# Kernel optimization log

Hardware: AMD Instinct MI355X
Metric: run time of the kernel (lower is better)

## Reference

```python
import math
import jax
import jax.numpy as jnp
from jax import lax
import numpy as np


D_MODEL = 2048
BATCH = 4
SEQ = 4096
DEPTH = 2

GRID_W = 64
CTX_LEN = 256
EPS = 1e-6
N_AB = (DEPTH + 1) // 2
N_CD = DEPTH // 2
D_FF = 4 * D_MODEL

RWKV_HEADS = 16
RWKV_HD = 64
RWKV_W = RWKV_HEADS * RWKV_HD
DECAY_LORA = 96
AAA_LORA = 96
GATE_LORA = 256
RWKV_COLS = 3 * RWKV_W + DECAY_LORA + AAA_LORA + GATE_LORA
GN_EPS = 64e-5

S5_W = 1024
S5_P = 16
S5_G = S5_W // S5_P
S5_N = 64
AB_IN = RWKV_COLS + S5_W
AB_MIX = RWKV_W + S5_W

SSD_HEADS = 32
SSD_HD = 64
SSD_W = SSD_HEADS * SSD_HD
SSD_GROUPS = 4
SSD_N = 128
SSD_CHUNK = 128
CONV_W = 5
XBC_W = SSD_W + 2 * SSD_GROUPS * SSD_N

ATT_HEADS = 16
KV_HEADS = 4
ATT_HD = 64
ATT_Q_W = ATT_HEADS * ATT_HD
ATT_KV_W = KV_HEADS * ATT_HD
WINDOW = 128
ATT_BLOCK = 128
ROPE_BASE = 10000.0

CD_IN = SSD_W + XBC_W + 2 * SSD_HEADS + ATT_Q_W + 2 * ATT_KV_W
CD_MIX = SSD_W + ATT_Q_W


def rmsnorm(x, g):
    xf = x.astype(jnp.float32)
    xf = xf * lax.rsqrt(jnp.mean(xf * xf, axis=-1, keepdims=True) + EPS)
    return xf.astype(x.dtype) * g


def modulate(h, shift, scale):
    return h * (1 + scale) + shift


def squared_relu_mlp(h, w1, w2):
    return jnp.square(jax.nn.relu(h @ w1)) @ w2


def token_shift(h, mu):
    prev = jnp.pad(h[:, :-1], ((0, 0), (1, 0), (0, 0)))
    nxt = jnp.pad(h[:, 1:], ((0, 0), (0, 1), (0, 0)))
    return h + mu[0] * (prev - h) + mu[1] * (nxt - h)


def dwconv_centred(h, w, b):
    pad = w.shape[0] // 2
    y = lax.conv_general_dilated(h, w[:, None, :], window_strides=(1,), padding=((pad, pad),),
                                 dimension_numbers=('NWC', 'WIO', 'NWC'), feature_group_count=h.shape[-1])
    return y + b


def rwkv7_scan(S0, r, w, k, v, kk, a, reverse):
    def step(S, inp):
        r_t, w_t, k_t, v_t, kk_t, a_t = inp
        s_kk = jnp.einsum('bhvk,bhk->bhv', S, kk_t)
        S = (S * w_t[:, :, None, :] - s_kk[..., None] * (kk_t * a_t)[:, :, None, :]
             + v_t[..., None] * k_t[:, :, None, :])
        return S, jnp.einsum('bhvk,bhk->bhv', S, r_t)
    xs = tuple(jnp.moveaxis(t, 1, 0) for t in (r, w, k, v, kk, a))
    S_fin, ys = lax.scan(step, S0, xs, reverse=reverse)
    return S_fin, jnp.moveaxis(ys, 0, 1)


def rwkv7_mix(p, S0, w0, w_up, a0, a_up, g_up, k_k, k_a, r_k, ln_g, ln_b):
    Bsz, L, _ = p.shape
    W = RWKV_W
    r, k, v, xw, xa, xg = jnp.split(p, [W, 2 * W, 3 * W, 3 * W + DECAY_LORA, 3 * W + DECAY_LORA + AAA_LORA], axis=-1)
    heads = lambda t: t.reshape(Bsz, L, RWKV_HEADS, RWKV_HD)
    g = jax.nn.sigmoid(xg) @ g_up
    kk = heads(k * k_k).astype(jnp.float32)
    kk = (kk / jnp.maximum(jnp.sqrt(jnp.sum(kk * kk, axis=-1, keepdims=True)), 1e-12)).astype(p.dtype)
    rh, vh = heads(r), heads(v)
    y = jnp.zeros_like(rh)
    bonus = jnp.zeros_like(rh)
    finals = []
    for d in range(2):
        w_log = -jax.nn.softplus(-(w0[d] + jnp.tanh(xw) @ w_up[d])) - 0.5
        decay = jnp.exp(-jnp.exp(w_log))
        a = jax.nn.sigmoid(a0[d] + xa @ a_up[d])
        kd = heads(k * (1 + (a - 1) * k_a))
        S_fin, yd = rwkv7_scan(S0[d], rh, heads(decay), kd, vh, kk, heads(a), reverse=(d == 1))
        y = y + yd
        bonus = bonus + jnp.sum(rh * kd * r_k, axis=-1, keepdims=True) * vh
        finals.append(S_fin)
    yf = y.astype(jnp.float32)
    mean = jnp.mean(yf, axis=-1, keepdims=True)
    var = jnp.mean(jnp.square(yf - mean), axis=-1, keepdims=True)
    yn = ((yf - mean) * lax.rsqrt(var + GN_EPS)).astype(p.dtype).reshape(Bsz, L, W)
    out = (yn * ln_g + ln_b + bonus.reshape(Bsz, L, W)) * g
    return out, (finals[0], finals[1])


def _cplx_combine(e1, e2):
    a1r, a1i, b1r, b1i = e1
    a2r, a2i, b2r, b2i = e2
    return (a2r * a1r - a2i * a1i, a2r * a1i + a2i * a1r,
            a2r * b1r - a2i * b1i + b2r, a2r * b1i + a2i * b1r + b2i)


def s5_scan(ug, A_re, A_im, log_dt, B_re, B_im, h0, reverse):
    lam_re = jnp.minimum(A_re, -1e-4)
    dt = jnp.exp(log_dt)[:, None]
    mag = jnp.exp(lam_re * dt)
    ab_re, ab_im = mag * jnp.cos(A_im * dt), mag * jnp.sin(A_im * dt)
    den = lam_re * lam_re + A_im * A_im
    f_re = ((ab_re - 1) * lam_re + ab_im * A_im) / den
    f_im = (ab_im * lam_re - (ab_re - 1) * A_im) / den
    bb_re = f_re[..., None] * B_re - f_im[..., None] * B_im
    bb_im = f_re[..., None] * B_im + f_im[..., None] * B_re
    if reverse:
        ug = jnp.flip(ug, 1)
    bu_re = jnp.einsum('blgp,gnp->blgn', ug, bb_re)
    bu_im = jnp.einsum('blgp,gnp->blgn', ug, bb_im)
    h0_re, h0_im = h0
    bu_re = bu_re.at[:, 0].add(ab_re * h0_re - ab_im * h0_im)
    bu_im = bu_im.at[:, 0].add(ab_re * h0_im + ab_im * h0_re)
    a_re = jnp.broadcast_to(ab_re, bu_re.shape)
    a_im = jnp.broadcast_to(ab_im, bu_im.shape)
    _, _, h_re, h_im = lax.associative_scan(_cplx_combine, (a_re, a_im, bu_re, bu_im), axis=1)
    final = (h_re[:, -1], h_im[:, -1])
    if reverse:
        h_re, h_im = jnp.flip(h_re, 1), jnp.flip(h_im, 1)
    return h_re, h_im, final


def s5_mix(u, h0, A_re, A_im, log_dt, B_re, B_im, C_re, C_im, D_skip, glu_w, glu_b):
    Bsz, L, _ = u.shape
    ug = u.reshape(Bsz, L, S5_G, S5_P)
    y = D_skip * u
    finals = []
    for d in range(2):
        h_re, h_im, fin = s5_scan(ug, A_re[d], A_im[d], log_dt[d], B_re[d], B_im[d], h0[d], reverse=(d == 1))
        yd = jnp.einsum('blgn,gpn->blgp', h_re, C_re[d]) - jnp.einsum('blgn,gpn->blgp', h_im, C_im[d])
        y = y + yd.reshape(Bsz, L, S5_W)
        finals.append(fin)
    y = jax.nn.gelu(y)
    y = y * jax.nn.sigmoid(y @ glu_w + glu_b)
    return y, (finals[0], finals[1])


def ssd_chunked(x, dt, A, Bm, Cm, h0):
    Bsz, L, H, P = x.shape
    G, N = Bm.shape[2], Bm.shape[3]
    R = H // G
    Q = SSD_CHUNK
    nc = L // Q
    xc = x.reshape(Bsz, nc, Q, G, R, P)
    dtc = dt.reshape(Bsz, nc, Q, G, R)
    Bc = Bm.reshape(Bsz, nc, Q, G, N)
    Cc = Cm.reshape(Bsz, nc, Q, G, N)
    A_cum = jnp.cumsum(dtc * A.reshape(G, R), axis=2)
    lower = jnp.tril(jnp.ones((Q, Q), dtype=bool))
    seg = A_cum[:, :, :, None] - A_cum[:, :, None, :]
    decay_ls = jnp.exp(jnp.where(lower[None, None, :, :, None, None], seg, -jnp.inf))
    cb = jnp.einsum('bclgn,bcsgn->bclsg', Cc, Bc)
    w_ls = cb[..., None] * decay_ls * dtc[:, :, None]
    y_diag = jnp.einsum('bclsgr,bcsgrp->bclgrp', w_ls, xc)
    to_end = jnp.exp(A_cum[:, :, -1:] - A_cum) * dtc
    states = jnp.einsum('bcsgn,bcsgr,bcsgrp->bcgrpn', Bc, to_end, xc)
    chunk_decay = jnp.exp(A_cum[:, :, -1])

    def step(h, inp):
        st, dec = inp
        return h * dec[..., None, None] + st, h

    h_fin, h_in = lax.scan(step, h0.reshape(Bsz, G, R, P, N),
                           (jnp.moveaxis(states, 1, 0), jnp.moveaxis(chunk_decay, 1, 0)))
    h_in = jnp.moveaxis(h_in, 0, 1)
    y_off = jnp.einsum('bclgn,bcgrpn,bclgr->bclgrp', Cc, h_in, jnp.exp(A_cum))
    return (y_diag + y_off).reshape(Bsz, L, H, P), h_fin.reshape(Bsz, H, P, N)


def ssd_mix(z, xbc, dt_raw, h0f, h0b, conv_w, conv_b, A_log, dt_bias, D_skip, norm_g):
    Bsz, L, _ = z.shape
    xbc = jax.nn.silu(dwconv_centred(xbc, conv_w, conv_b))
    xs, Bm, Cm = jnp.split(xbc, [SSD_W, SSD_W + SSD_GROUPS * SSD_N], axis=-1)
    xh = xs.reshape(Bsz, L, SSD_HEADS, SSD_HD)
    Bm = Bm.reshape(Bsz, L, SSD_GROUPS, SSD_N)
    Cm = Cm.reshape(Bsz, L, SSD_GROUPS, SSD_N)
    dt = jax.nn.softplus(dt_raw.reshape(Bsz, L, 2, SSD_HEADS) + dt_bias)
    A = -jnp.exp(A_log)
    flip = lambda t: jnp.flip(t, 1)
    y_f, hf = ssd_chunked(xh, dt[:, :, 0], A[0], Bm, Cm, h0f)
    y_b, hb = ssd_chunked(flip(xh), flip(dt[:, :, 1]), A[1], flip(Bm), flip(Cm), h0b)
    y = y_f + flip(y_b) + D_skip[:, None] * xh
    y = y.reshape(Bsz, L, SSD_W) * jax.nn.silu(z)
    yg = y.reshape(Bsz, L, SSD_GROUPS, SSD_W // SSD_GROUPS).astype(jnp.float32)
    yg = yg * lax.rsqrt(jnp.mean(yg * yg, axis=-1, keepdims=True) + EPS)
    return yg.reshape(Bsz, L, SSD_W).astype(z.dtype) * norm_g, hf, hb


def axial_rope_tables(rows):
    nf = ATT_HD // 4
    inv_freq = ROPE_BASE ** (-jnp.arange(nf, dtype=jnp.float32) / nf)
    row_id = jnp.repeat(jnp.arange(rows, dtype=jnp.float32), GRID_W)
    col_id = jnp.tile(jnp.arange(GRID_W, dtype=jnp.float32), rows)
    ang = jnp.stack([row_id[:, None] * inv_freq, col_id[:, None] * inv_freq], axis=1)
    return jnp.cos(ang), jnp.sin(ang)


def apply_rope(x, cos, sin):
    Bsz, L, H, D = x.shape
    xr = x.reshape(Bsz, L, H, 2, 2, D // 4)
    x1, x2 = xr[..., 0, :], xr[..., 1, :]
    c = cos[None, :, None].astype(x.dtype)
    s = sin[None, :, None].astype(x.dtype)
# ... rest of the reference not shown
```

## Files before the change

kernel.hip:

```cpp
#include <hip/hip_runtime.h>
#include <hip/hip_cooperative_groups.h>
#include <cstdio>
namespace cg = cooperative_groups;

typedef unsigned short u16;
using bf16x8 = __attribute__((ext_vector_type(8))) short;
using f32x4 = __attribute__((ext_vector_type(4))) float;
#define DEVI __device__ __forceinline__

constexpr int NB = 4, SEQ = 4096, CL = 256, LT = SEQ + CL, T = NB * LT, D = 2048, DFF = 8192;
constexpr int AB_IN = 4544, AB_INP = 4608, CD_IN = 6720, CD_INP = 6912;
constexpr int NTH = 512, NWV = 8;
constexpr int RCOLS = 3520;

constexpr size_t al256(size_t x) { return (x + 255) & ~(size_t)255; }
constexpr size_t OFF_MOD = 0;
constexpr size_t OFF_CX = al256(OFF_MOD + 2 * 5 * 12288 * 4);
constexpr size_t OFF_RK = al256(OFF_CX + (size_t)NB * CL * D * 4);
constexpr size_t OFF_DT = al256(OFF_RK + (size_t)2 * T * 16 * 4);
constexpr size_t OFF_S5E = al256(OFF_DT + (size_t)2 * T * 32 * 4);
constexpr size_t OFF_W16 = al256(OFF_S5E + (size_t)NB * 64 * 2 * 68 * 128 * 4);
constexpr size_t W_W1 = 0, W_W2 = 33554432, W_L = 67108864;
constexpr size_t W0_IN = W_L, W0_OUT = W0_IN + (size_t)AB_INP * D * 2, W0_LORA = W0_OUT + (size_t)D * D * 2,
                 W0_GLU = W0_LORA + (size_t)5120 * 512 * 2;
// ... 762 lines not shown
        buf[(1 * 8 + tt) * 64 + lane] = decay;
        buf[(2 * 8 + tt) * 64 + lane] = kd;
        buf[(3 * 8 + tt) * 64 + lane] = kk;
        buf[(4 * 8 + tt) * 64 + lane] = kk * a;
        buf[(5 * 8 + tt) * 64 + lane] = v;
      }
    };
    auto bulk = [&](int ch) {
#pragma unroll
      for (int i = 0; i < 2; ++i) {
        const int tt = sw * 2 + i;
        const float4* yp = (const float4*)(ybuf + ((((ch & 1) * 8 + tt) * 32 + (lane >> 1)) * 8) * 2);
        float4 q0 = yp[0], q1 = yp[1], q2 = yp[2], q3 = yp[3];
        float ya = (q0.x + q0.z) + (q1.x + q1.z) + (q2.x + q2.z) + (q3.x + q3.z);
        float yb = (q0.y + q0.w) + (q1.y + q1.w) + (q2.y + q2.w) + (q3.y + q3.w);
        int row = b * LT + dirpos(d, ch * 8 + tt);
        YR[(size_t)row * 1024 + h * 64 + lane] = f2bf((lane & 1) ? yb : ya);
      }
    };
    load_raw(0, R0);
    process(0, R0, bufs);
    load_raw(1, R1);
    load_raw(2, R2);
    load_raw(3, R3);
    load_raw(4, R0);
    lds_barrier();
    for (int ch = 0; ch < NCH; ch += 4) {
      if (ch > 0) bulk(ch - 1);
      process(ch + 1, R1, bufs + BW);
      load_raw(ch + 5, R1);
      lds_barrier();
      bulk(ch);
      process(ch + 2, R2, bufs);
      load_raw(ch + 6, R2);
      lds_barrier();
      bulk(ch + 1);
      process(ch + 3, R3, bufs + BW);
      load_raw(ch + 7, R3);
      lds_barrier();
      bulk(ch + 2);
      process(ch + 4, R0, bufs);
      load_raw(ch + 8, R0);
      lds_barrier();
    }
    lds_barrier();
    bulk(NCH - 1);
  } else {
    const int rp = tid >> 3, ks = tid & 7;
    float S[16];
#pragma unroll
    for (int i = 0; i < 16; ++i) S[i] = 0.f;
    lds_barrier();
    for (int ch = 0; ch < NCH; ++ch) {
      const float* buf = bufs + (ch & 1) * BW;
      struct Ops { float4 r4[2], w4[2], kd4[2], kk4[2], bb4[2]; float2 vv; };
      auto fetch = [&](Ops& o, int tt) {
        const float* bs = buf + tt * 64 + ks * 8;
#pragma unroll
        for (int i = 0; i < 2; ++i) {
          o.r4[i] = *(const float4*)(bs + 0 * 512 + i * 4);
          o.w4[i] = *(const float4*)(bs + 1 * 512 + i * 4);
          o.kd4[i] = *(const float4*)(bs + 2 * 512 + i * 4);
          o.kk4[i] = *(const float4*)(bs + 3 * 512 + i * 4);
          o.bb4[i] = *(const float4*)(bs + 4 * 512 + i * 4);
        }
        o.vv = *(const float2*)(buf + 5 * 512 + tt * 64 + rp * 2);
      };
      auto compute = [&](const Ops& o, int tt) {
        float dotA = 0.f, dotB = 0.f;
#pragma unroll
        for (int i = 0; i < 2; ++i) {
          dotA = fmaf(S[i * 4 + 0], o.kk4[i].x, dotA); dotA = fmaf(S[i * 4 + 1], o.kk4[i].y, dotA);
          dotA = fmaf(S[i * 4 + 2], o.kk4[i].z, dotA); dotA = fmaf(S[i * 4 + 3], o.kk4[i].w, dotA);
          dotB = fmaf(S[8 + i * 4 + 0], o.kk4[i].x, dotB); dotB = fmaf(S[8 + i * 4 + 1], o.kk4[i].y, dotB);
          dotB = fmaf(S[8 + i * 4 + 2], o.kk4[i].z, dotB); dotB = fmaf(S[8 + i * 4 + 3], o.kk4[i].w, dotB);
        }
        dotA = sum8(dotA);
        dotB = sum8(dotB);
        float yA = 0.f, yB = 0.f;
#pragma unroll
        for (int i = 0; i < 2; ++i) {
          S[i * 4 + 0] = S[i * 4 + 0] * o.w4[i].x + (o.vv.x * o.kd4[i].x - dotA * o.bb4[i].x);
          S[i * 4 + 1] = S[i * 4 + 1] * o.w4[i].y + (o.vv.x * o.kd4[i].y - dotA * o.bb4[i].y);
          S[i * 4 + 2] = S[i * 4 + 2] * o.w4[i].z + (o.vv.x * o.kd4[i].z - dotA * o.bb4[i].z);
          S[i * 4 + 3] = S[i * 4 + 3] * o.w4[i].w + (o.vv.x * o.kd4[i].w - dotA * o.bb4[i].w);
          S[8 + i * 4 + 0] = S[8 + i * 4 + 0] * o.w4[i].x + (o.vv.y * o.kd4[i].x - dotB * o.bb4[i].x);
          S[8 + i * 4 + 1] = S[8 + i * 4 + 1] * o.w4[i].y + (o.vv.y * o.kd4[i].y - dotB * o.bb4[i].y);
          S[8 + i * 4 + 2] = S[8 + i * 4 + 2] * o.w4[i].z + (o.vv.y * o.kd4[i].z - dotB * o.bb4[i].z);
          S[8 + i * 4 + 3] = S[8 + i * 4 + 3] * o.w4[i].w + (o.vv.y * o.kd4[i].w - dotB * o.bb4[i].w);
          yA = fmaf(S[i * 4 + 0], o.r4[i].x, yA); yA = fmaf(S[i * 4 + 1], o.r4[i].y, yA);
          yA = fmaf(S[i * 4 + 2], o.r4[i].z, yA); yA = fmaf(S[i * 4 + 3], o.r4[i].w, yA);
          yB = fmaf(S[8 + i * 4 + 0], o.r4[i].x, yB); yB = fmaf(S[8 + i * 4 + 1], o.r4[i].y, yB);
          yB = fmaf(S[8 + i * 4 + 2], o.r4[i].z, yB); yB = fmaf(S[8 + i * 4 + 3], o.r4[i].w, yB);
        }
        *(float2*)(ybuf + ((((ch & 1) * 8 + tt) * 32 + rp) * 8 + ks) * 2) = make_float2(yA, yB);
      };
      Ops o0, o1;
      fetch(o0, 0);
#pragma unroll 2
      for (int tt = 0; tt < 8; tt += 2) {
        fetch(o1, tt + 1);
        compute(o0, tt);
        fetch(o0, tt + 2 < 8 ? tt + 2 : 7);
        compute(o1, tt + 1);
      }
      lds_barrier();
    }
    lds_barrier();
  }
  lds_barrier();
}

DEVI void unpack8(uint4 v, float* f) {
  unsigned w[4] = {v.x, v.y, v.z, v.w};
#pragma unroll
  for (int i = 0; i < 4; ++i) { f[2 * i] = __uint_as_float(w[i] << 16); f[2 * i + 1] = __uint_as_float(w[i] & 0xFFFF0000u); }
}
DEVI void ph_rwkv_post(const Params& p, int gw, int nw) {
  const int lane = threadIdx.x & 63;
  const u16* P = (const u16*)(p.ws + OFF_BIG + B0_P);
  const u16* YR = (const u16*)(p.ws + OFF_BIG + B0_YR);
  const u16* G = (const u16*)(p.ws + OFF_BIG + B0_G);
  const float* RK = (const float*)(p.ws + OFF_RK);
  u16* CAT = (u16*)(p.ws + OFF_H);
  const int c0 = lane * 16, h = lane >> 2;
  for (int row = gw; row < T; row += nw) {
    int pos = row % LT;
    bool first = (pos == 0 || pos == CL), last = (pos == CL - 1 || pos == LT - 1);
    const u16* y0p = YR + (size_t)row * 1024 + c0;
    const u16* y1p = YR + (size_t)(T + row) * 1024 + c0;
    const u16* vp = P + (size_t)row * AB_INP + 2048 + c0;
    const u16* vpp = first ? vp : vp - AB_INP;
    const u16* vnp = last ? vp : vp + AB_INP;
    const u16* gp = G + (size_t)row * 1024 + c0;
    uint4 ra[2], rb[2], rv[2], rvp[2], rvn[2], rg[2];
#pragma unroll
    for (int i = 0; i < 2; ++i) {
      ra[i] = *(const uint4*)(y0p + i * 8); rb[i] = *(const uint4*)(y1p + i * 8);
      rv[i] = *(const uint4*)(vp + i * 8); rvp[i] = *(const uint4*)(vpp + i * 8); rvn[i] = *(const uint4*)(vnp + i * 8);
      rg[i] = *(const uint4*)(gp + i * 8);
    }
    const float rk = RK[(size_t)row * 16 + h] + RK[(size_t)(T + row) * 16 + h];
    const float fm = first ? 0.f : 1.f, lm = last ? 0.f : 1.f;
    float y[16], s1 = 0.f;
#pragma unroll
    for (int i = 0; i < 2; ++i) {
      float a[8], bq[8];
      unpack8(ra[i], a); unpack8(rb[i], bq);
#pragma unroll
      for (int e = 0; e < 8; ++e) { y[i * 8 + e] = a[e] + bq[e]; s1 += y[i * 8 + e]; }
    }
    s1 += dpp_xor1(s1); s1 += dpp_xor2(s1);
    const float mean = s1 * (1.f / 64.f);
    float s2 = 0.f;
#pragma unroll
    for (int e = 0; e < 16; ++e) { y[e] -= mean; s2 += y[e] * y[e]; }
    s2 += dpp_xor1(s2); s2 += dpp_xor2(s2);
    const float rs = rsqrtf(s2 * (1.f / 64.f) + 64e-5f);
#pragma unroll
    for (int i = 0; i < 2; ++i) {
      float vc[8], vq[8], vn[8], gg[8];
      unpack8(rv[i], vc); unpack8(rvp[i], vq); unpack8(rvn[i], vn); unpack8(rg[i], gg);
      unsigned o[4];
      const int cb = c0 + i * 8;
      float m0[8], m1[8], lg[8], lb[8];
      *(float4*)m0 = *(const float4*)(p.rwkv_mu + 2048 + cb); *(float4*)(m0 + 4) = *(const float4*)(p.rwkv_mu + 2048 + cb + 4);
      *(float4*)m1 = *(const float4*)(p.rwkv_mu + RCOLS + 2048 + cb); *(float4*)(m1 + 4) = *(const float4*)(p.rwkv_mu + RCOLS + 2048 + cb + 4);
      *(float4*)lg = *(const float4*)(p.rwkv_ln_g + cb); *(float4*)(lg + 4) = *(const float4*)(p.rwkv_ln_g + cb + 4);
      *(float4*)lb = *(const float4*)(p.rwkv_ln_b + cb); *(float4*)(lb + 4) = *(const float4*)(p.rwkv_ln_b + cb + 4);
#pragma unroll
      for (int e2 = 0; e2 < 4; ++e2) {
        float r2[2];
#pragma unroll
        for (int q = 0; q < 2; ++q) {
          int e = e2 * 2 + q;
          float v = vc[e] + m0[e] * (vq[e] * fm - vc[e]) + m1[e] * (vn[e] * lm - vc[e]);
          r2[q] = (y[i * 8 + e] * rs * lg[e] + lb[e] + rk * v) * gg[e];
        }
        o[e2] = pack2(r2[0], r2[1]);
      }
      *(uint4*)(CAT + (size_t)row * D + c0 + i * 8) = make_uint4(o[0], o[1], o[2], o[3]);
    }
  }
}

DEVI void ph_cd_prep(const Params& p, int bid, int nb, char* smem) {
  u16* P = (u16*)(p.ws + OFF_BIG + B1_P);
  u16* XBC = (u16*)(p.ws + OFF_BIG + B1_XBC);
  float* DT = (float*)(p.ws + OFF_DT);
  const size_t gtid = (size_t)bid * NTH + threadIdx.x, gstride = (size_t)nb * NTH;
  float2* tab = (float2*)smem;
  for (int i = threadIdx.x; i < 64 * 16; i += NTH) {
    int v = i >> 4, f = i & 15;
    float inv = exp2f(-(float)f * (13.287712379549449f / 16.f));
    float sn, cs;
    sincosf((float)v * inv, &sn, &cs);
    tab[i] = make_float2(cs, sn);
  }
  __syncthreads();
  for (size_t it = gtid; it < (size_t)T * 384; it += gstride) {
    int row = (int)(it / 384), c = (int)(it % 384) * 8;
    int pos = row % LT;
    int lo = pos < CL ? 0 : CL, hi = pos < CL ? CL : LT;
    float acc[8];
    {
      float4 b0 = *(const float4*)(p.ssd_conv_b + c), b1 = *(const float4*)(p.ssd_conv_b + c + 4);
      acc[0] = b0.x; acc[1] = b0.y; acc[2] = b0.z; acc[3] = b0.w; acc[4] = b1.x; acc[5] = b1.y; acc[6] = b1.z; acc[7] = b1.w;
    }
    uint4 xv[5];
#pragma unroll
    for (int j = 0; j < 5; ++j) {
      int pp = pos + j - 2;
      bool ok = (pp >= lo && pp < hi);
      xv[j] = *(const uint4*)(P + (size_t)(ok ? row + j - 2 : row) * CD_INP + 2048 + c);
    }
#pragma unroll
    for (int j = 0; j < 5; ++j) {
      int pp = pos + j - 2;
      float m = (pp >= lo && pp < hi) ? 1.f : 0.f;
      float x[8];
      unpack8(xv[j], x);
      float4 w0 = *(const float4*)(p.ssd_conv_w + j * 3072 + c), w1 = *(const float4*)(p.ssd_conv_w + j * 3072 + c + 4);
      acc[0] += m * w0.x * x[0]; acc[1] += m * w0.y * x[1]; acc[2] += m * w0.z * x[2]; acc[3] += m * w0.w * x[3];
      acc[4] += m * w1.x * x[4]; acc[5] += m * w1.y * x[5]; acc[6] += m * w1.z * x[6]; acc[7] += m * w1.w * x[7];
    }
    unsigned o[4];
#pragma unroll
    for (int e = 0; e < 4; ++e) {
      float a0 = acc[2 * e], a1 = acc[2 * e + 1];
      o[e] = pack2(a0 * sigmoidf(a0), a1 * sigmoidf(a1));
    }
    *(uint4*)(XBC + (size_t)row * 3072 + c) = make_uint4(o[0], o[1], o[2], o[3]);
  }
  for (size_t it = gtid; it < (size_t)T * 64; it += gstride) {
    int row = (int)(it >> 6), dh = (int)(it & 63);
    float x = bf2f(P[(size_t)row * CD_INP + 5120 + dh]) + p.ssd_dt_bias[dh];
    float sp = x > 20.f ? x : log1pf(expf(x));
    DT[((size_t)(dh >> 5) * T + row) * 32 + (dh & 31)] = sp;
  }
  for (size_t it = gtid; it < (size_t)NB * SEQ * 40; it += gstride) {
    int a = (int)(it & 1), hh = (int)((it >> 1) % 20);
    int tok = (int)(it / 40);
    int b = tok / SEQ, xp = tok % SEQ;
    int row = b * LT + CL + xp;
    int colbase = (hh < 16 ? 5184 + hh * 64 : 6208 + (hh - 16) * 64) + a * 32;
    const float2* tb = tab + (a == 0 ? (xp >> 6) : (xp & 63)) * 16;
    u16* q1 = P + (size_t)row * CD_INP + colbase;
    uint4 l0 = *(const uint4*)q1, l1 = *(const uint4*)(q1 + 8), h0 = *(const uint4*)(q1 + 16), h1 = *(const uint4*)(q1 + 24);
    float x1[16], x2[16];
    unpack8(l0, x1); unpack8(l1, x1 + 8); unpack8(h0, x2); unpack8(h1, x2 + 8);
    unsigned o1[8], o2[8];
#pragma unroll
    for (int e = 0; e < 8; ++e) {
      float2 t0 = tb[2 * e], t1 = tb[2 * e + 1];
      o1[e] = pack2(x1[2 * e] * t0.x - x2[2 * e] * t0.y, x1[2 * e + 1] * t1.x - x2[2 * e + 1] * t1.y);
      o2[e] = pack2(x1[2 * e] * t0.y + x2[2 * e] * t0.x, x1[2 * e + 1] * t1.y + x2[2 * e + 1] * t1.x);
    }
    *(uint4*)q1 = make_uint4(o1[0], o1[1], o1[2], o1[3]);
    *(uint4*)(q1 + 8) = make_uint4(o1[4], o1[5], o1[6], o1[7]);
    *(uint4*)(q1 + 16) = make_uint4(o2[0], o2[1], o2[2], o2[3]);
    *(uint4*)(q1 + 24) = make_uint4(o2[4], o2[5], o2[6], o2[7]);
  }
}

DEVI void ph_ssd_scan(const Params& p, int blk, char* smem) {
  const int d = blk & 1, h = (blk >> 1) & 31, b = blk >> 6;
  const int g = h >> 3;
  const int tid = threadIdx.x, wid = __builtin_amdgcn_readfirstlane(tid >> 6), lane = tid & 63, fr = lane & 15, fq = lane >> 4;
  const int lt = wid & 3, ph = wid >> 2;
  const int spt = wid & 3, snt0 = (wid >> 2) * 4;
  u16* Cs = (u16*)smem;
  u16* Bs = Cs + 64 * 136;
  u16* BTs = Bs + 64 * 136;
  u16* XT0 = BTs + 128 * 72;
  u16* XT1 = XT0 + 64 * 72;
  u16* Hb = XT1 + 64 * 72;
  float* cumt = (float*)(Hb + 64 * 136);
  const u16* XBC = (const u16*)(p.ws + OFF_BIG + B1_XBC);
  const float* DT = (const float*)(p.ws + OFF_DT) + (size_t)d * T * 32;
  u16* Y = d == 0 ? (u16*)(p.ws + OFF_H) : (u16*)(p.ws + OFF_BIG + B1_YB);
  const float A = -expf(p.ssd_A_log[d * 32 + h]);
  for (int i = tid; i < 64 * 136; i += NTH) Hb[i] = 0;
  f32x4 hst[4];
#pragma unroll
  for (int i = 0; i < 4; ++i) hst[i] = (f32x4){0.f, 0.f, 0.f, 0.f};
  const int ss = tid >> 3, sg = tid & 7;
  uint4 rB0, rB1, rC0, rC1, rX;
  float rdt;
  auto load_raw = [&](int ch) {
    int row = b * LT + dirpos(d, ch * 64 + ss);
    const u16* base = XBC + (size_t)row * 3072;
    rB0 = *(const uint4*)(base + 2048 + g * 128 + sg * 16);
    rB1 = *(const uint4*)(base + 2048 + g * 128 + sg * 16 + 8);
    rC0 = *(const uint4*)(base + 2560 + g * 128 + sg * 16);
    rC1 = *(const uint4*)(base + 2560 + g * 128 + sg * 16 + 8);
    rX = *(const uint4*)(base + h * 64 + sg * 8);
    int rowl = b * LT + dirpos(d, ch * 64 + lane);
    rdt = DT[(size_t)rowl * 32 + h];
  };
  constexpr int NCH = LT / 64;
  load_raw(0);
  for (int ch = 0; ch < NCH; ++ch) {
    float cum = rdt * A;
#pragma unroll
    for (int off = 1; off < 64; off <<= 1) {
      float t = __shfl_up(cum, off);
      if (lane >= off) cum += t;
    }
    const float cum63 = __shfl(cum, 63);
    const float my_cum = __shfl(cum, ss), my_dt = __shfl(rdt, ss);
    __syncthreads();
    {
      *(uint4*)(Bs + ss * 136 + sg * 16) = rB0;
      *(uint4*)(Bs + ss * 136 + sg * 16 + 8) = rB1;
      *(uint4*)(Cs + ss * 136 + sg * 16) = rC0;
      *(uint4*)(Cs + ss * 136 + sg * 16 + 8) = rC1;
      unsigned wb[8] = {rB0.x, rB0.y, rB0.z, rB0.w, rB1.x, rB1.y, rB1.z, rB1.w};
#pragma unroll
      for (int e = 0; e < 8; ++e) {
        BTs[(sg * 16 + 2 * e) * 72 + ss] = (u16)(wb[e] & 0xFFFFu);
        BTs[(sg * 16 + 2 * e + 1) * 72 + ss] = (u16)(wb[e] >> 16);
      }
      unsigned wx[4] = {rX.x, rX.y, rX.z, rX.w};
      const float s0 = my_dt, s1 = my_dt * __expf(cum63 - my_cum);
#pragma unroll
      for (int e = 0; e < 4; ++e) {
        float x0 = __uint_as_float(wx[e] << 16), x1 = __uint_as_float(wx[e] & 0xFFFF0000u);
        XT0[(sg * 8 + 2 * e) * 72 + ss] = f2bf(x0 * s0);
        XT0[(sg * 8 + 2 * e + 1) * 72 + ss] = f2bf(x1 * s0);
        XT1[(sg * 8 + 2 * e) * 72 + ss] = f2bf(x0 * s1);
        XT1[(sg * 8 + 2 * e + 1) * 72 + ss] = f2bf(x1 * s1);
      }
      if (wid == 0) cumt[lane] = cum;
#pragma unroll
      for (int i = 0; i < 4; ++i)
#pragma unroll
        for (int j = 0; j < 4; ++j) Hb[(spt * 16 + fq * 4 + j) * 136 + (snt0 + i) * 16 + fr] = f2bf(hst[i][j]);
    }
    __syncthreads();
    load_raw(ch + 1 < NCH ? ch + 1 : ch);
    if (ch >= CL / 64) {
      bf16x8 cf[4];
#pragma unroll
      for (int kn = 0; kn < 4; ++kn) cf[kn] = *(const bf16x8*)(Cs + (lt * 16 + fr) * 136 + kn * 32 + fq * 8);
      const float cl = cumt[lt * 16 + fr];
      float pv[4][4];
#pragma unroll
      for (int st = 0; st < 4; ++st) {
        if (st <= lt) {
          f32x4 acc = (f32x4){0.f, 0.f, 0.f, 0.f};
#pragma unroll
          for (int kn = 0; kn < 4; ++kn) {
            bf16x8 a = *(const bf16x8*)(Bs + (st * 16 + fr) * 136 + kn * 32 + fq * 8);
            acc = __builtin_amdgcn_mfma_f32_16x16x32_bf16(a, cf[kn], acc, 0, 0, 0);
          }
          const float4 cs4 = *(const float4*)(cumt + st * 16 + fq * 4);
          const float csv[4] = {cs4.x, cs4.y, cs4.z, cs4.w};
#pragma unroll
          for (int j = 0; j < 4; ++j) {
            const int sidx = st * 16 + fq * 4 + j, lidx = lt * 16 + fr;
            float w = acc[j] * __expf(fminf(cl - csv[j], 0.f));
            pv[st][j] = (sidx <= lidx) ? w : 0.f;
          }
        } else {
#pragma unroll
          for (int j = 0; j < 4; ++j) pv[st][j] = 0.f;
        }
      }
      bf16x8 pb[2];
#pragma unroll
      for (int ks = 0; ks < 2; ++ks) {
        pb[ks] = mk_bf16x8(pack2(pv[ks * 2][0], pv[ks * 2][1]), pack2(pv[ks * 2][2], pv[ks * 2][3]),
                           pack2(pv[ks * 2 + 1][0], pv[ks * 2 + 1][1]), pack2(pv[ks * 2 + 1][2], pv[ks * 2 + 1][3]));
      }
      const float ecl = __expf(cl);
      const int orow = b * LT + dirpos(d, ch * 64 + lt * 16 + fr);
#pragma unroll
      for (int pi = 0; pi < 2; ++pi) {
        const int pt = ph * 2 + pi;
        f32x4 ya = (f32x4){0.f, 0.f, 0.f, 0.f};
#pragma unroll
        for (int kn = 0; kn < 4; ++kn) {
          bf16x8 a = *(const bf16x8*)(Hb + (pt * 16 + fr) * 136 + kn * 32 + fq * 8);
          ya = __builtin_amdgcn_mfma_f32_16x16x32_bf16(a, cf[kn], ya, 0, 0, 0);
        }
        ya *= ecl;
#pragma unroll
        for (int ks = 0; ks < 2; ++ks) {
          if (ks * 2 <= lt) {
            const u16* xp = XT0 + (pt * 16 + fr) * 72 + ks * 32 + fq * 4;
            uint2 lo = *(const uint2*)xp, hi = *(const uint2*)(xp + 16);
            ya = __builtin_amdgcn_mfma_f32_16x16x32_bf16(mk_bf16x8(lo.x, lo.y, hi.x, hi.y), pb[ks], ya, 0, 0, 0);
          }
        }
        *(uint2*)(Y + (size_t)orow * 2048 + h * 64 + pt * 16 + fq * 4) = make_uint2(pack2(ya[0], ya[1]), pack2(ya[2], ya[3]));
      }
    }
    {
      const float e63 = __expf(cum63);
      bf16x8 xa[2];
#pragma unroll
      for (int ks = 0; ks < 2; ++ks) xa[ks] = *(const bf16x8*)(XT1 + (spt * 16 + fr) * 72 + ks * 32 + fq * 8);
#pragma unroll
      for (int i = 0; i < 4; ++i) {
        f32x4 acc = hst[i] * e63;
#pragma unroll
        for (int ks = 0; ks < 2; ++ks) {
          bf16x8 bq = *(const bf16x8*)(BTs + ((snt0 + i) * 16 + fr) * 72 + ks * 32 + fq * 8);
          acc = __builtin_amdgcn_mfma_f32_16x16x32_bf16(xa[ks], bq, acc, 0, 0, 0);
        }
        hst[i] = acc;
      }
    }
  }
  __syncthreads();
}

DEVI void ph_attn(const Params& p, int first_blk, int nblk, char* smem) {
  const int tid = threadIdx.x, wid = tid >> 6, lane = tid & 63;
  const int fr = lane & 15, fq = lane >> 4;
  const int hr = wid & 3, qsub = wid >> 2;
  u16* Ks = (u16*)smem;
  u16* VTs = Ks + 64 * 72;
  const u16* P = (const u16*)(p.ws + OFF_BIG + B1_P);
  u16* CAT = (u16*)(p.ws + OFF_BIG + B1_CAT);
  for (int task = first_blk; task < NB * 4 * 64; task += nblk) {
    const int qt = task & 63, hkv = (task >> 6) & 3, b = task >> 8;
    const int hq = hkv * 4 + hr;
    const int q0 = qt * 64;
    const int qw0 = q0 + qsub * 32;
    bf16x8 qf[2][2];
#pragma unroll
    for (int nt = 0; nt < 2; ++nt) {
      const u16* qp = P + (size_t)(b * LT + CL + qw0 + nt * 16 + fr) * CD_INP + 5184 + hq * 64 + fq * 8;
#pragma unroll
      for (int ks = 0; ks < 2; ++ks) {
        uint4 v = *(const uint4*)(qp + ks * 32);
        unsigned w[4] = {v.x, v.y, v.z, v.w};
        unsigned o[4];
#pragma unroll
        for (int e = 0; e < 4; ++e)
          o[e] = pack2(__uint_as_float(w[e] << 16) * 0.125f, __uint_as_float(w[e] & 0xFFFF0000u) * 0.125f);
        qf[nt][ks] = mk_bf16x8(o[0], o[1], o[2], o[3]);
      }
    }
    f32x4 O[4][2];
#pragma unroll
    for (int dt = 0; dt < 4; ++dt)
#pragma unroll
      for (int nt = 0; nt < 2; ++nt) O[dt][nt] = (f32x4){0.f, 0.f, 0.f, 0.f};
    float mrun[2], lrun[2];
    const float sink = p.attn_sink[hq];
#pragma unroll
    for (int nt = 0; nt < 2; ++nt) { mrun[nt] = sink; lrun[nt] = fq == 0 ? 1.f : 0.f; }
    const int kb0 = max(0, q0 - 128), kb1 = min(SEQ, q0 + 64 + 128);
    const int nband = (kb1 - kb0) >> 6;
    for (int tile = 0; tile < 4 + nband; ++tile) {
      const bool isctx = tile < 4;
      const int kbase = isctx ? tile * 64 : kb0 + (tile - 4) * 64;
      const int krow0 = b * LT + (isctx ? kbase : CL + kbase);
      __syncthreads();
      {
        int key = tid >> 3, seg = tid & 7;
        uint4 kv = *(const uint4*)(P + (size_t)(krow0 + key) * CD_INP + 6208 + hkv * 64 + seg * 8);
        *(uint4*)(Ks + key * 72 + seg * 8) = kv;
        int key2 = tid & 63, seg2 = tid >> 6;
        uint4 vv = *(const uint4*)(P + (size_t)(krow0 + key2) * CD_INP + 6464 + hkv * 64 + seg2 * 8);
        unsigned w[4] = {vv.x, vv.y, vv.z, vv.w};
#pragma unroll
        for (int e = 0; e < 4; ++e) {
          VTs[(seg2 * 8 + 2 * e) * 72 + key2] = (u16)(w[e] & 0xFFFFu);
          VTs[(seg2 * 8 + 2 * e + 1) * 72 + key2] = (u16)(w[e] >> 16);
        }
      }
      __syncthreads();
      f32x4 ST[4][2];
#pragma unroll
      for (int mt = 0; mt < 4; ++mt) {
        bf16x8 a0 = *(const bf16x8*)(Ks + (mt * 16 + fr) * 72 + fq * 8);
        bf16x8 a1 = *(const bf16x8*)(Ks + (mt * 16 + fr) * 72 + 32 + fq * 8);
#pragma unroll
        for (int nt = 0; nt < 2; ++nt) {
          f32x4 z = (f32x4){0.f, 0.f, 0.f, 0.f};
          z = __builtin_amdgcn_mfma_f32_16x16x32_bf16(a0, qf[nt][0], z, 0, 0, 0);
          ST[mt][nt] = __builtin_amdgcn_mfma_f32_16x16x32_bf16(a1, qf[nt][1], z, 0, 0, 0);
        }
      }
      if (!isctx) {
#pragma unroll
        for (int mt = 0; mt < 4; ++mt)
#pragma unroll
          for (int nt = 0; nt < 2; ++nt)
#pragma unroll
            for (int j = 0; j < 4; ++j) {
              int dlt = (qw0 + nt * 16 + fr) - (kbase + mt * 16 + fq * 4 + j);
              if (dlt > 128 || dlt < -128) ST[mt][nt][j] = -INFINITY;
            }
      }
      bf16x8 pb[2][2];
#pragma unroll
      for (int nt = 0; nt < 2; ++nt) {
        float mx = -INFINITY;
#pragma unroll
        for (int mt = 0; mt < 4; ++mt)
#pragma unroll
          for (int j = 0; j < 4; ++j) mx = fmaxf(mx, ST[mt][nt][j]);
        mx = fmaxf(mx, __shfl_xor(mx, 16));
        mx = fmaxf(mx, __shfl_xor(mx, 32));
        float mn = fmaxf(mrun[nt], mx);
        float alpha = __expf(mrun[nt] - mn);
        mrun[nt] = mn;
        float ls = 0.f;
        float pv[4][4];
#pragma unroll
        for (int mt = 0; mt < 4; ++mt)
#pragma unroll
          for (int j = 0; j < 4; ++j) { pv[mt][j] = __expf(ST[mt][nt][j] - mn); ls += pv[mt][j]; }
        lrun[nt] = lrun[nt] * alpha + ls;
#pragma unroll
        for (int dt = 0; dt < 4; ++dt) O[dt][nt] *= alpha;
#pragma unroll
        for (int ks = 0; ks < 2; ++ks) {
          pb[nt][ks] = mk_bf16x8(pack2(pv[ks * 2][0], pv[ks * 2][1]), pack2(pv[ks * 2][2], pv[ks * 2][3]),
                                 pack2(pv[ks * 2 + 1][0], pv[ks * 2 + 1][1]), pack2(pv[ks * 2 + 1][2], pv[ks * 2 + 1][3]));
        }
      }
#pragma unroll
      for (int dt = 0; dt < 4; ++dt)
#pragma unroll
        for (int ks = 0; ks < 2; ++ks) {
          const u16* vp = VTs + (dt * 16 + fr) * 72 + ks * 32 + fq * 4;
          uint2 lo = *(const uint2*)vp, hi = *(const uint2*)(vp + 16);
          bf16x8 a = mk_bf16x8(lo.x, lo.y, hi.x, hi.y);
#pragma unroll
          for (int nt = 0; nt < 2; ++nt) O[dt][nt] = __builtin_amdgcn_mfma_f32_16x16x32_bf16(a, pb[nt][ks], O[dt][nt], 0, 0, 0);
        }
    }
#pragma unroll
    for (int nt = 0; nt < 2; ++nt) {
      float l = lrun[nt];
      l += __shfl_xor(l, 16);
      l += __shfl_xor(l, 32);
      float inv = 1.f / l;
      u16* op = CAT + (size_t)(b * LT + CL + qw0 + nt * 16 + fr) * 3072 + 2048 + hq * 64 + fq * 4;
#pragma unroll
      for (int dt = 0; dt < 4; ++dt)
        *(uint2*)(op + dt * 16) = make_uint2(cvt_pk_bf16(O[dt][nt][0] * inv, O[dt][nt][1] * inv), cvt_pk_bf16(O[dt][nt][2] * inv, O[dt][nt][3] * inv));
    }
  }
}

DEVI void ph_ssd_combine(const Params& p, int gw, int nw) {
  int lane = threadIdx.x & 63;
  const u16* P = (const u16*)(p.ws + OFF_BIG + B1_P);
  const u16* XBC = (const u16*)(p.ws + OFF_BIG + B1_XBC);
  const u16* YF = (const u16*)(p.ws + OFF_H);
  const u16* YB = (const u16*)(p.ws + OFF_BIG + B1_YB);
  u16* CAT = (u16*)(p.ws + OFF_BIG + B1_CAT);
  for (int it = gw; it < NB * SEQ * 4; it += nw) {
    int grp = it & 3, tok = it >> 2;
    int row = (tok / SEQ) * LT + CL + (tok % SEQ);
    int ch = grp * 512 + lane * 8;
    float dsk = p.ssd_D[ch >> 6];
    uint4 yf = *(const uint4*)(YF + (size_t)row * 2048 + ch), yb = *(const uint4*)(YB + (size_t)row * 2048 + ch);
    uint4 xv = *(const uint4*)(XBC + (size_t)row * 3072 + ch), zv = *(const uint4*)(P + (size_t)row * CD_INP + ch);
    unsigned a[4] = {yf.x, yf.y, yf.z, yf.w}, bq[4] = {yb.x, yb.y, yb.z, yb.w}, xq[4] = {xv.x, xv.y, xv.z, xv.w},
             zq[4] = {zv.x, zv.y, zv.z, zv.w};
    float y[8];
    float ss = 0.f;
#pragma unroll
    for (int i = 0; i < 4; ++i) {
#pragma unroll
      for (int e = 0; e < 2; ++e) {
        float f = e ? __uint_as_float(a[i] & 0xFFFF0000u) : __uint_as_float(a[i] << 16);
        float bb = e ? __uint_as_float(bq[i] & 0xFFFF0000u) : __uint_as_float(bq[i] << 16);
        float xx = e ? __uint_as_float(xq[i] & 0xFFFF0000u) : __uint_as_float(xq[i] << 16);
        float zz = e ? __uint_as_float(zq[i] & 0xFFFF0000u) : __uint_as_float(zq[i] << 16);
        float v = (f + bb + dsk * xx) * (zz * sigmoidf(zz));
        y[i * 2 + e] = v;
        ss += v * v;
      }
    }
    ss = wave_sum(ss);
    float sc = rsqrtf(ss * (1.f / 512.f) + 1e-6f);
    float4 g0 = *(const float4*)(p.ssd_norm_g + ch), g1 = *(const float4*)(p.ssd_norm_g + ch + 4);
    *(uint4*)(CAT + (size_t)row * 3072 + ch) =
        make_uint4(pack2(y[0] * sc * g0.x, y[1] * sc * g0.y), pack2(y[2] * sc * g0.z, y[3] * sc * g0.w),
                   pack2(y[4] * sc * g1.x, y[5] * sc * g1.y), pack2(y[6] * sc * g1.z, y[7] * sc * g1.w));
  }
}

DEVI void ph_final(const Params& p, int gw, int nw) {
  int lane = threadIdx.x & 63;
  for (int it = gw; it < NB * SEQ; it += nw) {
    float* row = p.out + (size_t)it * D;
    float4 v[8];
    float ss = 0.f;
#pragma unroll
    for (int i = 0; i < 8; ++i) {
      v[i] = *(const float4*)(row + (i * 64 + lane) * 4);
      ss += v[i].x * v[i].x + v[i].y * v[i].y + v[i].z * v[i].z + v[i].w * v[i].w;
    }
    ss = wave_sum(ss);
    float rs = rsqrtf(ss * (1.f / D) + 1e-6f);
#pragma unroll
    for (int i = 0; i < 8; ++i) {
      int c = (i * 64 + lane) * 4;
      float4 g = *(const float4*)(p.final_g + c);
      *(float4*)(row + c) = make_float4(v[i].x * rs * g.x, v[i].y * rs * g.y, v[i].z * rs * g.z, v[i].w * rs * g.w);
    }
  }
}

#include <vector>

#define XB_TMO      128
#define XB_XCNT(j)  (256  + 64 * (j))
#define XB_XSUB(j)  (1280 + 64 * (j))
#define XB_XGEN(j)  (2304 + 64 * (j))
#define XB_TOP      3328
#define XB_TOPGEN   3392
#define XCD_BAR_WORDS 3456
#define XB_SPIN_CAP (1u << 21)

__device__ __forceinline__ unsigned xb_ld(unsigned* p)              { return __hip_atomic_load(p, __ATOMIC_RELAXED, __HIP_MEMORY_SCOPE_AGENT); }
__device__ __forceinline__ unsigned xb_add(unsigned* p, unsigned v) { return __hip_atomic_fetch_add(p, v, __ATOMIC_RELAXED, __HIP_MEMORY_SCOPE_AGENT); }
__device__ __forceinline__ unsigned xb_xcc_id() { return (unsigned)__builtin_amdgcn_s_getreg((3 << 11) | 20) & 0xFu; }
#define XB_SPIN(cond, bar) do { unsigned _sp = 0; while (cond) { __builtin_amdgcn_s_sleep(1); \
    if ((++_sp & 255u) == 0u) { if (xb_ld(&(bar)[XB_TMO])) break; if (_sp > XB_SPIN_CAP) { atomicAdd(&(bar)[XB_TMO], 1u); break; } } } } while (0)

struct XcdBarrier {
    unsigned* bar; unsigned x;
    volatile LAS unsigned* st;
};

__device__ __forceinline__ XcdBarrier xcd_barrier_post(unsigned* bar, volatile LAS unsigned* st) {
    XcdBarrier b; b.bar = bar; b.x = xb_xcc_id(); b.st = st;
    if (threadIdx.x == 0) (void)xb_add(&bar[XB_XCNT(b.x)], 1u);
    return b;
}
__device__ __forceinline__ void xcd_barrier_complete(unsigned* bar, unsigned x, unsigned& nloc, unsigned& nx) {
    const unsigned G = gridDim.x * gridDim.y * gridDim.z;
    unsigned sum, cnt, mine, sp = 0u;
    for (;;) {
        sum = 0u; cnt = 0u; mine = 0u;
#pragma unroll
        for (unsigned j = 0; j < 16; ++j) { const unsigned c = xb_ld(&bar[XB_XCNT(j)]); sum += c; cnt += (c > 0u) ? 1u : 0u; mine = (j == x) ? c : mine; }
        if (sum == G) break;
        __builtin_amdgcn_s_sleep(1);
        if ((++sp & 255u) == 0u) { if (xb_ld(&bar[XB_TMO])) break; if (sp > XB_SPIN_CAP) { atomicAdd(&bar[XB_TMO], 1u); break; } }
    }
    nloc = mine > 0u ? mine : 1u; nx = cnt > 0u ? cnt : 1u;
}

__device__ __forceinline__ void xcd_barrier(const XcdBarrier& b) {
    asm volatile("s_waitcnt vmcnt(0)" ::: "memory");
    __syncthreads();
    if (threadIdx.x == 0) {
        unsigned* bar = b.bar;
        __builtin_amdgcn_s_waitcnt(0);
        unsigned nloc = b.st[0], nx = b.st[1];
        if (nloc == 0u) { xcd_barrier_complete(bar, b.x, nloc, nx); b.st[0] = nloc; b.st[1] = nx; }
        const unsigned old = xb_add(&bar[XB_XSUB(b.x)], 1u);
        const unsigned gen = old / nloc;
        if (old + 1u == (gen + 1u) * nloc) {
            __builtin_amdgcn_fence(__ATOMIC_RELEASE, "agent");
            asm volatile("s_waitcnt vmcnt(0)" ::: "memory");
            const unsigned og = xb_add(&bar[XB_TOP], 1u);
            const unsigned tg = og / nx;
            if (og + 1u == (tg + 1u) * nx) xb_add(&bar[XB_TOPGEN], 1u);
            else XB_SPIN(xb_ld(&bar[XB_TOPGEN]) == tg, bar);
            __builtin_amdgcn_fence(__ATOMIC_ACQUIRE, "agent");
            xb_add(&bar[XB_XGEN(b.x)], 1u);
            asm volatile("s_waitcnt vmcnt(0)" ::: "memory");
        } else {
            XB_SPIN(xb_ld(&bar[XB_XGEN(b.x)]) == gen, bar);
            __builtin_amdgcn_fence(__ATOMIC_ACQUIRE, "agent");
            asm volatile("s_waitcnt vmcnt(0)" ::: "memory");
        }
    }
    __syncthreads();
}


DEVI void sub_barrier(unsigned* ctr, unsigned nblocks) {
  asm volatile("s_waitcnt vmcnt(0)" ::: "memory");
  __syncthreads();
  if (threadIdx.x == 0) {
    __builtin_amdgcn_fence(__ATOMIC_RELEASE, "agent");
    asm volatile("s_waitcnt vmcnt(0)" ::: "memory");
    __hip_atomic_fetch_add(ctr, 1u, __ATOMIC_RELAXED, __HIP_MEMORY_SCOPE_AGENT);
    unsigned sp = 0;
    while (__hip_atomic_load(ctr, __ATOMIC_RELAXED, __HIP_MEMORY_SCOPE_AGENT) < nblocks) {
      __builtin_amdgcn_s_sleep(1);
      if (++sp > (1u << 24)) break;
    }
    __builtin_amdgcn_fence(__ATOMIC_ACQUIRE, "agent");
    asm volatile("s_waitcnt vmcnt(0)" ::: "memory");
  }
  __syncthreads();
}

#ifndef REPEAT_MASK
#define REPEAT_MASK 0
#endif
#ifndef PROBE_K
#define PROBE_K -1
#define PROBE_ID 0
#endif
constexpr int NPH = 21;
constexpr int SMEM_BYTES = STAGE_BYTES + 16;

template <class Epi>
DEVI void run_gemm(const Params& p, LAS unsigned char* lds, const u16* A, const u16* Bt, int K, int nN, int xonly, int bid, int nb,
                   const Epi& E) {
  Order S;
  S.init(xonly ? 64 : 68, nN, nb, bid, xonly);
  Gemm g{A, Bt, K};
  gemm_phase(lds, g, S, E);
}

DEVI void run_phase(const Params& p, int ph, int bid, int nb, char* smem, LAS unsigned char* lds) {
  char* ws = p.ws;
  u16* H = (u16*)(ws + OFF_H);
  const int gw = bid * NWV + (threadIdx.x >> 6), nw = nb * NWV;
#ifdef ONLY_PHASE
  ph = ONLY_PHASE;
#endif
  switch (ph) {
    case 0:
      ph_mod(p, bid, nb, smem);
      __syncthreads();
      ph_convert(p, 0, bid, nb, smem);
      break;
    case 1: ph_norm(p, 0, 0, true, false, bid, nb); break;
    case 2:
      run_gemm(p, lds, H, (const u16*)(ws + OFF_W16 + W0_IN), D, AB_INP / 256, 0, bid, nb,
               EpiBf16<0>{(u16*)(ws + OFF_BIG + B0_P), AB_INP, 0, 0});
      break;
    case 3:
      ph_lora_in(p, bid, nb);
      ph_s5_pass1(p, gw, nw, smem);
      break;
    case 4:
      run_gemm(p, lds, (const u16*)(ws + OFF_BIG + B0_LIN), (const u16*)(ws + OFF_W16 + W0_LORA), 512, 20, 0, bid, nb,
               EpiBf16<0>{(u16*)(ws + OFF_BIG + B0_WL), 1024, 1024, (size_t)T * 1024});
      ph_s5_prefix(p, nw - 1 - gw, nw);
      break;
    case 5:
      if (bid < 128) ph_rwkv_scan(p, bid, smem);
      else {
        ph_s5_pass2(p, (bid - 128) * NWV + (threadIdx.x >> 6), (nb - 128) * NWV, smem);
        sub_barrier((unsigned*)(ws + OFF_BAR), (unsigned)(nb - 128));
        run_gemm(p, lds, (const u16*)(ws + OFF_BIG + B0_YG), (const u16*)(ws + OFF_W16 + W0_GLU), 1024, 4, 0, bid - 128, nb - 128,
                 EpiGlu{(const u16*)(ws + OFF_BIG + B0_YG), H, p.s5_glu_b});
      }
      break;
    case 6:
      ph_rwkv_post(p, gw, nw);
      break;
    case 7:
      run_gemm(p, lds, H, (const u16*)(ws + OFF_W16 + W0_OUT), D, 8, 0, bid, nb, EpiResid{p, 0, 2, 1});
      break;
    case 8: ph_norm(p, 0, 1, false, false, bid, nb); break;
    case 9:
      run_gemm(p, lds, H, (const u16*)(ws + OFF_W16 + W_W1), D, 32, 0, bid, nb, EpiBf16<1>{(u16*)(ws + OFF_BIG), DFF, 0, 0});
      break;
    case 10:
      run_gemm(p, lds, (const u16*)(ws + OFF_BIG), (const u16*)(ws + OFF_W16 + W_W2), DFF, 8, 0, bid, nb, EpiResid{p, 0, 5, 0});
      break;
    case 11:
      ph_convert(p, 1, bid, nb, smem);
      ph_norm(p, 1, 0, false, false, bid, nb);
      break;
    case 12:
      run_gemm(p, lds, H, (const u16*)(ws + OFF_W16 + W1_IN), D, CD_INP / 256, 0, bid, nb,
               EpiBf16<0>{(u16*)(ws + OFF_BIG + B1_P), CD_INP, 0, 0});
      break;
    case 13: ph_cd_prep(p, bid, nb, smem); break;
    case 14:
      ph_ssd_scan(p, bid, smem);
      __syncthreads();
      ph_attn(p, bid, nb, smem);
      break;
    case 15: ph_ssd_combine(p, gw, nw); break;
    case 16:
      run_gemm(p, lds, (const u16*)(ws + OFF_BIG + B1_CAT), (const u16*)(ws + OFF_W16 + W1_OUT), 3072, 8, 1, bid, nb,
               EpiResid{p, 1, 2, 0});
      break;
    case 17: ph_norm(p, 1, 1, false, true, bid, nb); break;
    case 18:
      run_gemm(p, lds, H, (const u16*)(ws + OFF_W16 + W_W1), D, 32, 1, bid, nb, EpiBf16<1>{(u16*)(ws + OFF_BIG), DFF, 0, 0});
      break;
    case 19:
      run_gemm(p, lds, (const u16*)(ws + OFF_BIG), (const u16*)(ws + OFF_W16 + W_W2), DFF, 8, 1, bid, nb, EpiResid{p, 1, 5, 0});
      break;
    case 20: ph_final(p, gw, nw); break;
    case 105:
      if (bid >= 128) ph_s5_pass2(p, (bid - 128) * NWV + (threadIdx.x >> 6), (nb - 128) * NWV, smem);
      break;
    case 205:
      if (bid < 128) ph_rwkv_scan(p, bid, smem);
      break;
    case 114: ph_ssd_scan(p, bid, smem); break;
    case 214: ph_attn(p, bid, nb, smem); break;
    default: break;
  }
}

__global__ void __launch_bounds__(512, 2) fwd_megakernel(Params p) {
  extern __shared__ __attribute__((aligned(16))) unsigned char shm[];
  char* smem = (char*)shm;
  LAS unsigned char* lds = (LAS unsigned char*)shm;
  cg::grid_group grid = cg::this_grid();
  volatile LAS unsigned* bst = (volatile LAS unsigned*)(lds + STAGE_BYTES);
  if (threadIdx.x < 4) bst[threadIdx.x] = 0u;
  __syncthreads();
  const XcdBarrier xb = xcd_barrier_post((unsigned*)(p.ws + OFF_BAR), bst);
#define GSYNC(k) do { if ((k) == 0) grid.sync(); else xcd_barrier(xb); } while (0)
#define PHASE(k)                                                    \
  if (p.ph_lo <= (k) && (k) < p.ph_hi) {                            \
    run_phase(p, (k), blockIdx.x, gridDim.x, smem, lds);            \
    if ((REPEAT_MASK >> (k)) & 1) {                                 \
      GSYNC(k);                                                     \
      run_phase(p, (k), blockIdx.x, gridDim.x, smem, lds);          \
    }                                                               \
    if ((k) == PROBE_K) {                                           \
      GSYNC(k);                                                     \
      run_phase(p, PROBE_ID, blockIdx.x, gridDim.x, smem, lds);     \
    }                                                               \
    if ((k) + 1 < p.ph_hi) GSYNC(k);                                \
  }
  PHASE(0) PHASE(1) PHASE(2) PHASE(3) PHASE(4) PHASE(5) PHASE(6) PHASE(7) PHASE(8) PHASE(9) PHASE(10)
  PHASE(11) PHASE(12) PHASE(13) PHASE(14) PHASE(15) PHASE(16) PHASE(17) PHASE(18) PHASE(19) PHASE(20)
#undef PHASE
}

#ifndef SINGLE_LAUNCH
#define SINGLE_LAUNCH 1
#endif

extern "C" void kernel_launch(void* const* d_in, const int* in_sizes, int n_in, void* d_out, int out_size, void* d_ws,
                              size_t ws_size, hipStream_t stream) {
  if (ws_size < WS_NEEDED) {
    fprintf(stderr, "workspace too small: %zu < %zu\n", ws_size, (size_t)WS_NEEDED);
    return;
  }
  Params p{};
  const float** fp = (const float**)&p;
  for (int i = 0; i < 43; ++i) fp[i] = (const float*)d_in[i];
  p.out = (float*)d_out;
  p.ws = (char*)d_ws;
  static int grid_blocks = 0;
  if (!grid_blocks) {
    int dev = 0, cus = 0, per_cu = 0;
    hipGetDevice(&dev);
    hipDeviceGetAttribute(&cus, hipDeviceAttributeMultiprocessorCount, dev);
    hipFuncSetAttribute((const void*)fwd_megakernel, hipFuncAttributeMaxDynamicSharedMemorySize, SMEM_BYTES);
    hipOccupancyMaxActiveBlocksPerMultiprocessor(&per_cu, fwd_megakernel, NTH, SMEM_BYTES);
    if (per_cu > 1) per_cu = 1;
    grid_blocks = cus * per_cu;
  }
  hipMemsetAsync((char*)d_ws + OFF_BAR, 0, BAR_BYTES, stream);
#if SINGLE_LAUNCH
  p.ph_lo = 0;
  p.ph_hi = NPH;
  void* args[] = {&p};
  hipError_t e = hipLaunchCooperativeKernel((void*)fwd_megakernel, dim3(grid_blocks), dim3(NTH), args, SMEM_BYTES, stream);
  if (e != hipSuccess) fprintf(stderr, "cooperative launch failed: %s (grid %d)\n", hipGetErrorString(e), grid_blocks);
#else
  for (int ph = 0; ph < NPH; ++ph) {
    p.ph_lo = ph;
    p.ph_hi = ph + 1;
    fwd_megakernel<<<256, NTH, SMEM_BYTES, stream>>>(p);
  }
#endif
}
```

Baseline: 6.218 ms.

## Move S5 GLU gemm to rwkv_post phase and use DPP prefix scan

Drops the sub-barrier inside phase 5 and moves the S5 GLU gemm from the non-scan blocks into phase 6, where it runs across all blocks after ph_rwkv_post. This removes the custom partial-grid barrier and spreads the gemm over the whole grid, at the cost of making phase 6 longer and dropping its overlap with the RWKV scan. The SSD chunk cumulative sum switches from a shfl_up loop to DPP row shifts plus readlane fix-ups, which is meant to cut the cost of the per-chunk wave prefix sum.

Result: no change. 6.186 ms (-0.5%).

```diff
diff --git a/kernel.hip b/kernel.hip
--- a/kernel.hip
+++ b/kernel.hip
@@ -1088,12 +1088,17 @@
   load_raw(0);
   for (int ch = 0; ch < NCH; ++ch) {
     float cum = rdt * A;
-#pragma unroll
-    for (int off = 1; off < 64; off <<= 1) {
-      float t = __shfl_up(cum, off);
-      if (lane >= off) cum += t;
-    }
-    const float cum63 = __shfl(cum, 63);
+    cum += __int_as_float(__builtin_amdgcn_update_dpp(0, __float_as_int(cum), 0x111, 0xF, 0xF, true));
+    cum += __int_as_float(__builtin_amdgcn_update_dpp(0, __float_as_int(cum), 0x112, 0xF, 0xF, true));
+    cum += __int_as_float(__builtin_amdgcn_update_dpp(0, __float_as_int(cum), 0x114, 0xF, 0xF, true));
+    cum += __int_as_float(__builtin_amdgcn_update_dpp(0, __float_as_int(cum), 0x118, 0xF, 0xF, true));
+    {
+      const float t0 = __int_as_float(__builtin_amdgcn_readlane(__float_as_int(cum), 15));
+      const float t1 = __int_as_float(__builtin_amdgcn_readlane(__float_as_int(cum), 31));
+      const float t2 = __int_as_float(__builtin_amdgcn_readlane(__float_as_int(cum), 47));
+      cum += (lane >= 16 ? t0 : 0.f) + (lane >= 32 ? t1 : 0.f) + (lane >= 48 ? t2 : 0.f);
+    }
+    const float cum63 = __int_as_float(__builtin_amdgcn_readlane(__float_as_int(cum), 63));
     const float my_cum = __shfl(cum, ss), my_dt = __shfl(rdt, ss);
     __syncthreads();
     {
@@ -1468,24 +1473,6 @@
     __syncthreads();
 }
 
-
-DEVI void sub_barrier(unsigned* ctr, unsigned nblocks) {
-  asm volatile("s_waitcnt vmcnt(0)" ::: "memory");
-  __syncthreads();
-  if (threadIdx.x == 0) {
-    __builtin_amdgcn_fence(__ATOMIC_RELEASE, "agent");
-    asm volatile("s_waitcnt vmcnt(0)" ::: "memory");
-    __hip_atomic_fetch_add(ctr, 1u, __ATOMIC_RELAXED, __HIP_MEMORY_SCOPE_AGENT);
-    unsigned sp = 0;
-    while (__hip_atomic_load(ctr, __ATOMIC_RELAXED, __HIP_MEMORY_SCOPE_AGENT) < nblocks) {
-      __builtin_amdgcn_s_sleep(1);
-      if (++sp > (1u << 24)) break;
-    }
-    __builtin_amdgcn_fence(__ATOMIC_ACQUIRE, "agent");
-    asm volatile("s_waitcnt vmcnt(0)" ::: "memory");
-  }
-  __syncthreads();
-}
 
 #ifndef REPEAT_MASK
 #define REPEAT_MASK 0
@@ -1535,15 +1522,12 @@
       break;
     case 5:
       if (bid < 128) ph_rwkv_scan(p, bid, smem);
-      else {
-        ph_s5_pass2(p, (bid - 128) * NWV + (threadIdx.x >> 6), (nb - 128) * NWV, smem);
-        sub_barrier((unsigned*)(ws + OFF_BAR), (unsigned)(nb - 128));
-        run_gemm(p, lds, (const u16*)(ws + OFF_BIG + B0_YG), (const u16*)(ws + OFF_W16 + W0_GLU), 1024, 4, 0, bid - 128, nb - 128,
-                 EpiGlu{(const u16*)(ws + OFF_BIG + B0_YG), H, p.s5_glu_b});
-      }
+      else ph_s5_pass2(p, (bid - 128) * NWV + (threadIdx.x >> 6), (nb - 128) * NWV, smem);
       break;
     case 6:
       ph_rwkv_post(p, gw, nw);
+      run_gemm(p, lds, (const u16*)(ws + OFF_BIG + B0_YG), (const u16*)(ws + OFF_W16 + W0_GLU), 1024, 4, 0, bid, nb,
+               EpiGlu{(const u16*)(ws + OFF_BIG + B0_YG), H, p.s5_glu_b});
       break;
     case 7:
       run_gemm(p, lds, H, (const u16*)(ws + OFF_W16 + W0_OUT), D, 8, 0, bid, nb, EpiResid{p, 0, 2, 1});
```
